# Optimization experiments

Hardware: AMD Instinct MI355X
Metric: run time of the kernel (lower is better)

The kernel has to match this reference:

```python
import jax, jax.numpy as jnp
from jax import lax

D_MODEL = 2048
BATCH = 2
SEQ = 16384
DEPTH = 2

CTX_LEN = 256
GRID_W = 64

RWKV_HEAD_DIM = 64
RWKV_W = 3 * D_MODEL // 8
RWKV_HEADS = RWKV_W // RWKV_HEAD_DIM
DECAY_LORA = 64
AAA_LORA = 64
GATE_LORA = 128
RWKV_COLS = 3 * RWKV_W + DECAY_LORA + AAA_LORA + GATE_LORA
CONV_W = D_MODEL // 4
CONV_COLS = 3 * CONV_W
RET_HEAD_DIM = 128
RET_W = D_MODEL - RWKV_W - CONV_W
RET_HEADS = RET_W // RET_HEAD_DIM
RET_COLS = 4 * RET_W
RET_CHUNK = 128
IN_COLS = RWKV_COLS + CONV_COLS + RET_COLS
D_FF = ((8 * D_MODEL // 3 + 255) // 256) * 256
ROPE_BASE = 10000.0
ROPE_PAIRS = RET_HEAD_DIM // 4
NORM_EPS = 1e-6
RWKV_GN_EPS = 64e-5


def _rmsnorm(x, g):
    x32 = x.astype(jnp.float32)
    return x32 * lax.rsqrt(jnp.mean(x32 * x32, axis=-1, keepdims=True) + NORM_EPS) * g


def _head_norm(y, eps):
    y = y.astype(jnp.float32)
    mu = jnp.mean(y, axis=-1, keepdims=True)
    var = jnp.mean(jnp.square(y - mu), axis=-1, keepdims=True)
    return (y - mu) * lax.rsqrt(var + eps)


def _dwconv3(z, w):
    zp = jnp.pad(z, ((0, 0), (1, 1), (0, 0)))
    return zp[:, :-2] * w[:, 0] + zp[:, 1:-1] * w[:, 1] + zp[:, 2:] * w[:, 2]


def _token_lerp(z, mu):
    zp = jnp.pad(z, ((0, 0), (1, 1), (0, 0)))
    nb = 0.5 * (zp[:, :-2] + zp[:, 2:])
    return z + (nb - z) * mu


def _axial_rope_tables(row, col):
    freqs = 1.0 / (ROPE_BASE ** (jnp.arange(ROPE_PAIRS, dtype=jnp.float32) / ROPE_PAIRS))
    ang = jnp.concatenate([row[:, None] * freqs, col[:, None] * freqs], axis=-1)
    return jnp.cos(ang), jnp.sin(ang)


def _apply_rope(u, cos, sin):
    half = RET_HEAD_DIM // 2
    u1, u2 = u[..., :half], u[..., half:]
    return jnp.concatenate([u1 * cos - u2 * sin, u1 * sin + u2 * cos], axis=-1)


def _rwkv_features(z, mu, w0, w_up, a0, a_up, g_up, k_k, k_a):
    z = _token_lerp(z, mu)
    o = 3 * RWKV_W
    r, k, v, wd, ad, gd = jnp.split(
        z, [RWKV_W, 2 * RWKV_W, o, o + DECAY_LORA, o + DECAY_LORA + AAA_LORA], axis=-1)
    b, t = z.shape[:2]
    kk = (k * k_k).reshape(b, t, RWKV_HEADS, RWKV_HEAD_DIM)
    kk = kk / jnp.maximum(jnp.sqrt(jnp.sum(kk * kk, axis=-1, keepdims=True)), 1e-12)
    kk = kk.reshape(b, t, RWKV_W)
    tw = jnp.tanh(wd)
    decays, keys, rates = [], [], []
    for d in range(2):
        w_log = -jax.nn.softplus(-(w0[d] + tw @ w_up[d])) - 0.5
        decays.append(jnp.exp(-jnp.exp(w_log)))
        a = jax.nn.sigmoid(a0[d] + ad @ a_up[d])
        rates.append(a)
        keys.append(k * (1.0 + (a - 1.0) * k_a))
    g = jax.nn.sigmoid(gd) @ g_up
    return r, v, kk, decays, keys, rates, g


def _wkv7_scan(r, w, k, v, kk, a, s0, reverse):
    b, t = r.shape[:2]

    def tm(u):
        return u.astype(jnp.float32).reshape(b, t, RWKV_HEADS, RWKV_HEAD_DIM).transpose(1, 0, 2, 3)

    xs = (tm(r), tm(w), tm(k), tm(v), tm(-kk), tm(kk * a))

    def step(s, inp):
        r_t, w_t, k_t, v_t, na_t, b_t = inp
        sa = jnp.einsum('bhij,bhj->bhi', s, na_t)
        s = s * w_t[:, :, None, :] + sa[..., None] * b_t[:, :, None, :] + v_t[..., None] * k_t[:, :, None, :]
        return s, jnp.einsum('bhij,bhj->bhi', s, r_t)

    s, ys = lax.scan(step, s0, xs, reverse=reverse)
    return ys.transpose(1, 0, 2, 3), s


def _rwkv_bi(feats, s0_f, s0_b):
    r, v, kk, decays, keys, rates, _ = feats
    y_f, s_f = _wkv7_scan(r, decays[0], keys[0], v, kk, rates[0], s0_f, False)
    y_b, s_b = _wkv7_scan(r, decays[1], keys[1], v, kk, rates[1], s0_b, True)
    return y_f + y_b, s_f, s_b


def _rwkv_out(y, feats, r_k, lnx_g, lnx_b):
    r, v, _, _, keys, _, g = feats
    b, t = r.shape[:2]
    shp = (b, t, RWKV_HEADS, RWKV_HEAD_DIM)
    k_mid = 0.5 * (keys[0] + keys[1])
    bonus = jnp.sum(r.reshape(shp) * k_mid.reshape(shp) * r_k, axis=-1, keepdims=True) * v.reshape(shp)
    out = _head_norm(y, RWKV_GN_EPS).reshape(b, t, RWKV_W) * lnx_g + lnx_b + bonus.reshape(b, t, RWKV_W)
    return out * g


def _conv_mix(z, conv_w):
    gate_b, gate_c, h = jnp.split(z, 3, axis=-1)
    return gate_b * _dwconv3(gate_c * h, conv_w)


def _ret_prepare(z, rope):
    q, k, v, g = jnp.split(z, 4, axis=-1)
    b, n = z.shape[:2]

    def heads(u):
        return u.reshape(b, n, RET_HEADS, RET_HEAD_DIM).transpose(0, 2, 1, 3)

    q, k, v = heads(q) * (RET_HEAD_DIM ** -0.5), heads(k), heads(v)
    if rope is not None:
        q, k = _apply_rope(q, *rope), _apply_rope(k, *rope)
    return q, k, v, g


def _retention_scan(q, k, v, log_gamma, r0, strict):
    b, h, n, _ = q.shape
    nc = n // RET_CHUNK

    def chunks(u):
        return u.astype(jnp.float32).reshape(b, h, nc, RET_CHUNK, u.shape[-1]).transpose(2, 0, 1, 3, 4)

    idx = jnp.arange(RET_CHUNK, dtype=jnp.float32)
    diff = idx[:, None] - idx[None, :]
    keep = diff > 0 if strict else diff >= 0
    d_in = jnp.where(keep, jnp.exp(log_gamma[:, None, None] * jnp.maximum(diff, 0.0)), 0.0)
    xi = jnp.exp(log_gamma[:, None] * (idx + 1.0))[..., None]
    zeta = jnp.exp(log_gamma[:, None] * (RET_CHUNK - 1.0 - idx))[..., None]
    g_chunk = jnp.exp(log_gamma * RET_CHUNK)[:, None, None]

    def step(r, inp):
        qi, ki, vi = inp
        s = jnp.einsum('bhnd,bhmd->bhnm', qi, ki) * d_in
        y = jnp.einsum('bhnm,bhmv->bhnv', s, vi) + jnp.einsum('bhnd,bhdv->bhnv', qi, r) * xi
        r = r * g_chunk + jnp.einsum('bhmd,bhmv->bhdv', ki * zeta, vi)
        return r, y

    r, ys = lax.scan(step, r0, (chunks(q), chunks(k), chunks(v)))
    return ys.transpose(1, 2, 0, 3, 4).reshape(b, h, n, -1), r


def _retention_bi(q, k, v, r0_f, r0_b, lg_f, lg_b):
    flip = lambda u: jnp.flip(u, axis=2)
    y_f, r_f = _retention_scan(q, k, v, lg_f, r0_f, False)
    y_b, r_b = _retention_scan(flip(q), flip(k), flip(v), lg_b, r0_b, True)
    return y_f + flip(y_b), r_f, r_b


def _ret_out(y, g, ret_norm_g):
    b, h, n, d = y.shape
    yn = _head_norm(y, NORM_EPS).transpose(0, 2, 1, 3).reshape(b, n, h * d) * ret_norm_g
    return jax.nn.silu(g) * yn


def _conv_ffn(h, up, cw, down):
    u = _dwconv3(h @ up, cw)
    gt, vl = jnp.split(u, 2, axis=-1)
    return (jax.nn.silu(gt) * vl) @ down


def setup_inputs(seed: int = 0) -> dict:
    key = jax.random.key(seed)
    ks = iter(jax.random.split(key, 32))
    f32 = jnp.float32
    L, D = DEPTH, D_MODEL

    def nrm(shape, s):
        return s * jax.random.normal(next(ks), shape, f32)

    return {
        "x": nrm((BATCH, SEQ, D), 1.0),
        "c": nrm((BATCH, D), 1.0),
        "ctx": nrm((BATCH, CTX_LEN, D), 1.0),
        "c_ctx": nrm((D,), 1.0),
        "mod_w": nrm((L, D, 6 * D), 0.3 * D ** -0.5),
        "mod_b": nrm((L, 6 * D), 0.05),
        "norm1_g": 1.0 + nrm((L, D), 0.05),
        "norm2_g": 1.0 + nrm((L, D), 0.05),
        "w_in": nrm((L, D, IN_COLS), D ** -0.5),
        "tshift_mu": jax.random.uniform(next(ks), (L, RWKV_COLS), f32),
        "w0": jax.random.uniform(next(ks), (L, 2, RWKV_W), f32, minval=-5.0, maxval=1.0),
        "w_up": nrm((L, 2, DECAY_LORA, RWKV_W), 0.5 * DECAY_LORA ** -0.5),
        "a0": nrm((L, 2, RWKV_W), 0.5),
        "a_up": nrm((L, 2, AAA_LORA, RWKV_W), 0.5 * AAA_LORA ** -0.5),
        "g_up": nrm((L, GATE_LORA, RWKV_W), GATE_LORA ** -0.5),
        "k_k": 0.85 + nrm((L, RWKV_W), 0.05),
        "k_a": 1.0 + nrm((L, RWKV_W), 0.05),
        "r_k": nrm((L, RWKV_HEADS, RWKV_HEAD_DIM), 0.1),
        "lnx_g": 1.0 + nrm((L, RWKV_W), 0.05),
        "lnx_b": nrm((L, RWKV_W), 0.02),
        "conv_w": nrm((L, CONV_W, 3), 3 ** -0.5),
        "ret_norm_g": 1.0 + nrm((L, RET_W), 0.05),
        "w_out": nrm((L, D, D), D ** -0.5),
        "ffn_up": nrm((L, D, 2 * D_FF), D ** -0.5),
        "ffn_conv": nrm((L, 2 * D_FF, 3), 3 ** -0.5),
        "ffn_down": nrm((L, D_FF, D), D_FF ** -0.5),
        "final_norm_g": 1.0 + nrm((D,), 0.05),
    }


def reference(x, c, ctx, c_ctx, mod_w, mod_b, norm1_g, norm2_g, w_in, tshift_mu, w0, w_up,
              a0, a_up, g_up, k_k, k_a, r_k, lnx_g, lnx_b, conv_w, ret_norm_g, w_out,
              ffn_up, ffn_conv, ffn_down, final_norm_g):
    f32 = jnp.float32
    bsz, n, _ = x.shape
    rows = n // GRID_W
    row = jnp.repeat(jnp.arange(rows, dtype=f32), GRID_W)
    col = jnp.tile(jnp.arange(GRID_W, dtype=f32), rows)
    rope = _axial_rope_tables(row, col)
    hidx = jnp.arange(RET_HEADS, dtype=f32)
    lg_f = jnp.log1p(-jnp.exp2(-5.0 - hidx))
    lg_b = jnp.log1p(-jnp.exp2(-5.5 - hidx))
    s_zero = jnp.zeros((bsz, RWKV_HEADS, RWKV_HEAD_DIM, RWKV_HEAD_DIM), f32)
    r_zero = jnp.zeros((bsz, RET_HEADS, RET_HEAD_DIM, RET_HEAD_DIM), f32)

    xl = x.astype(f32)
    xc = ctx.astype(f32)
    silu_c = jax.nn.silu(c.astype(f32))
    silu_cc = jax.nn.silu(c_ctx.astype(f32))
    split_at = [RWKV_COLS, RWKV_COLS + CONV_COLS]

    for l in range(DEPTH):
        last = l == DEPTH - 1
        ml = [m[:, None, :] for m in jnp.split(silu_c @ mod_w[l] + mod_b[l], 6, axis=-1)]
        mc = jnp.split(silu_cc @ mod_w[l] + mod_b[l], 6, axis=-1)
        rwkv_p = (tshift_mu[l], w0[l], w_up[l], a0[l], a_up[l], g_up[l], k_k[l], k_a[l])

        zc = (_rmsnorm(xc, norm1_g[l]) * (1.0 + mc[1]) + mc[0]) @ w_in[l]
        zl = (_rmsnorm(xl, norm1_g[l]) * (1.0 + ml[1]) + ml[0]) @ w_in[l]
        zc_rw, zc_cv, zc_rt = jnp.split(zc, split_at, axis=-1)
        zl_rw, zl_cv, zl_rt = jnp.split(zl, split_at, axis=-1)

        feats_c = _rwkv_features(zc_rw, *rwkv_p)
        yc_rw, s_f, s_b = _rwkv_bi(feats_c, s_zero, s_zero)
        feats_l = _rwkv_features(zl_rw, *rwkv_p)
        yl_rw, _, _ = _rwkv_bi(feats_l, s_f, s_b)

        qc, kc, vc, gc = _ret_prepare(zc_rt, None)
        yc_rt, r_f, r_b = _retention_bi(qc, kc, vc, r_zero, r_zero, lg_f, lg_b)
        ql, kl, vl, gl = _ret_prepare(zl_rt, rope)
        yl_rt, _, _ = _retention_bi(ql, kl, vl, r_f, r_b, lg_f, lg_b)

        mix_l = jnp.concatenate([
            _rwkv_out(yl_rw, feats_l, r_k[l], lnx_g[l], lnx_b[l]),
            _conv_mix(zl_cv, conv_w[l]),
            _ret_out(yl_rt, gl, ret_norm_g[l]),
        ], axis=-1)
        xl = xl + ml[2] * (mix_l @ w_out[l])
        xl = xl + ml[5] * _conv_ffn(_rmsnorm(xl, norm2_g[l]) * (1.0 + ml[4]) + ml[3],
                                    ffn_up[l], ffn_conv[l], ffn_down[l])

        if not last:
            mix_c = jnp.concatenate([
                _rwkv_out(yc_rw, feats_c, r_k[l], lnx_g[l], lnx_b[l]),
                _conv_mix(zc_cv, conv_w[l]),
                _ret_out(yc_rt, gc, ret_norm_g[l]),
            ], axis=-1)
            xc = xc + mc[2] * (mix_c @ w_out[l])
# ... rest of the reference not shown
```

## Files before the change

kernel.hip:

```cpp
#include <hip/hip_runtime.h>
#include <hip/hip_cooperative_groups.h>
#include <cstdio>
#include <cstdint>
namespace cg = cooperative_groups;

typedef unsigned short u16;
typedef short bf16x8 __attribute__((ext_vector_type(8)));
typedef float f32x4 __attribute__((ext_vector_type(4)));
typedef float f2 __attribute__((ext_vector_type(2)));
#define UFOR(v, n) _Pragma("unroll") for (int v = 0; v < (n); ++v)

#define DM 2048
#define TL 16384
#define CTX 256
#define ML 32768
#define MT 33280
#define RW 768
#define RWC 2560
#define CRC 4608
#define INC 7168
#define DFF 5632
#define NTHREADS 512
#define LDS_BYTES 147456

// ... 471 lines not shown
  bool first = true;
  for (int L = bid_; L < nwg; L += G) {
    const bool has_next = (L + G) < nwg;
    if (has_next) tile_coords<EPI>(L + G, nM, nN, nbrow, npn, nseq0, nseq1);
    gemm_tile<EPI, K, K>(A, Bt, brow, pn * BM, pn, seq0, seq1, e, first, has_next, nbrow, npn * BM);
    first = false;
    brow = nbrow; pn = npn; seq0 = nseq0; seq1 = nseq1;
  }
  __syncthreads();
}

#define OFF_P2 (832 * MIB)
#define P2_PARTS 11
__device__ __forceinline__ void gemm_ctx_splitk_down(const u16* A, const u16* Bt, float* P2, const EpiArgs& e0) {
  const int tid_ = tidx(); const int bid_ = bidx(); (void)tid_;
  for (int u = bid_; u < 16 * P2_PARTS; u += gridDim.x) {
    const int tile = u / P2_PARTS, part = u % P2_PARTS, pm = 128 + (tile >> 3), pn = tile & 7;
    EpiArgs e = e0; e.part = P2 + (size_t)part * 512 * DM;
    const long koff = (long)part * (DFF / P2_PARTS);
    gemm_tile<EPI_PART, DFF, DFF / P2_PARTS>(A + koff, Bt + koff, (long)pm * BM, pn * BM, pn, 0, 0, e, true, false, 0, 0);
  }
  __syncthreads();
}

#define R_QS 0
#define R_KS 17408
#define R_KT 34816
#define R_VT 53248
#define R_SS 71680
#define R_RT 80896
#define R_KT2 34816
#define R_KT2B 71680
__device__ __forceinline__ float lg_gamma(int h, int dir) { return log1pf(-exp2f(-(dir ? 5.5f : 5.0f) - (float)h)); }

__device__ __forceinline__ bf16x8 ldsfrag(int base, int row, int ldb, int kel) {
  return *(const bf16x8*)(smem + base + row * ldb + kel * 2);
}
#define MFMA16(a, b, c) __builtin_amdgcn_mfma_f32_16x16x32_bf16(a, b, c, 0, 0, 0)
__device__ __forceinline__ bf16x8 ldsfrag_sw(int base, int row, int ks, int fq) {
  return *(const bf16x8*)(smem + base + row * 144 + ((((ks << 2) | fq) ^ ((row >> 3) & 7)) << 4));
}
#define LDSFRAG_SWN(base, N, ks, pl0, pl1, rowoff) \
  (*(const bf16x8*)(smem + (base) + (rowoff) + (N) * 2304 + ((((ks) ^ (((N) >> 1) & 1)) << 6)) + (((N) & 1) ? (pl1) : (pl0))))

#define R_TAB 115712
struct RetRaw { uint4 q1, q2, k1, k2, v1, v2; float4 c0, c1, s0, s1; };
__device__ __forceinline__ void ret_issue(KP p, RetRaw& R, int tid_, int mode, int base, int rev, int h, int rope, int t0) {
  const u16* zcr = (const u16*)(p->ws + OFF_ZCR);
  const float* rc = (const float*)(p->ws + OFF_ROPE);
  const float* rs = rc + TL * 64;
  const int i = tid_ >> 3, g = tid_ & 7;
  const int nr = rev ? (base + 63 - i) : (base + i);
  const u16* zr = zcr + (size_t)nr * CRC + 1536 + h * 128;
  R.k1 = *(const uint4*)(zr + 768 + g * 8); R.k2 = *(const uint4*)(zr + 768 + 64 + g * 8);
  R.v1 = *(const uint4*)(zr + 1536 + g * 8); R.v2 = *(const uint4*)(zr + 1536 + 64 + g * 8);
  if (mode == 0) { R.q1 = *(const uint4*)(zr + g * 8); R.q2 = *(const uint4*)(zr + 64 + g * 8); }
  if (rope) {
    const int t = t0 + (rev ? (63 - i) : i);
    const float* cp = rc + (size_t)t * 64 + g * 8; const float* sp = rs + (size_t)t * 64 + g * 8;
    R.c0 = *(const float4*)cp; R.c1 = *(const float4*)(cp + 4); R.s0 = *(const float4*)sp; R.s1 = *(const float4*)(sp + 4);
  }
}
__device__ __forceinline__ void ret_stage(const RetRaw& R, int tid_, int mode, int rope, float zf, float zb) {
  const int i = tid_ >> 3, g = tid_ & 7;
  float q1[8], q2[8], k1[8], k2[8], v1[8], v2[8];
  unpack8(R.k1, k1); unpack8(R.k2, k2); unpack8(R.v1, v1); unpack8(R.v2, v2);
  if (mode == 0) { unpack8(R.q1, q1); unpack8(R.q2, q2); }
  if (rope) {
    const float cc[8] = {R.c0.x, R.c0.y, R.c0.z, R.c0.w, R.c1.x, R.c1.y, R.c1.z, R.c1.w};
    const float ss[8] = {R.s0.x, R.s0.y, R.s0.z, R.s0.w, R.s1.x, R.s1.y, R.s1.z, R.s1.w};
    UFOR(x, 8) {
      const float c = cc[x], s = ss[x];
      const float a = k1[x], b = k2[x]; k1[x] = a * c - b * s; k2[x] = a * s + b * c;
      if (mode == 0) { const float a2 = q1[x], b2 = q2[x]; q1[x] = a2 * c - b2 * s; q2[x] = a2 * s + b2 * c; }
    }
  }
  u16* VT = (u16*)(smem + R_VT);
  const int isw = i ^ (g << 3);
  UFOR(x, 8) { VT[(g * 8 + x) * 72 + isw] = f2bf(v1[x]); VT[(64 + g * 8 + x) * 72 + isw] = f2bf(v2[x]); }
  u16* KT = (u16*)(smem + R_KT);
  UFOR(x, 8) { KT[(g * 8 + x) * 72 + isw] = f2bf(k1[x] * zf); KT[(64 + g * 8 + x) * 72 + isw] = f2bf(k2[x] * zf); }
  if (mode == 1) {
    u16* KB = (u16*)(smem + R_KT2B);
    UFOR(x, 8) { KB[(g * 8 + x) * 72 + isw] = f2bf(k1[x] * zb); KB[(64 + g * 8 + x) * 72 + isw] = f2bf(k2[x] * zb); }
  } else {
    const float sc = 0.08838834764831845f;
    UFOR(x, 8) { q1[x] *= sc; q2[x] *= sc; }
    *(uint4*)(smem + R_QS + i * 272 + g * 16) = pack8(q1); *(uint4*)(smem + R_QS + i * 272 + 128 + g * 16) = pack8(q2);
    *(uint4*)(smem + R_KS + i * 272 + g * 16) = pack8(k1); *(uint4*)(smem + R_KS + i * 272 + 128 + g * 16) = pack8(k2);
  }
}

#define NSEG 21
__device__ __forceinline__ int seg_c0(int s) { return (s * 256) / NSEG; }
__device__ __forceinline__ void phase_ret_summaries(KP p) {
  const int tid_ = tidx(); const int bid_ = bidx(); (void)bid_;
  p = kp_launder(p);
  float* KV = (float*)(p->ws + OFF_KV);
  const int lane = tid_ & 63, w = tid_ >> 6, fr = lane & 15, fq = lane >> 4;
  const int ti = tid_ >> 3;
  const int pl0 = fr * 144 + ((fq ^ (fr >> 3)) << 4), pl1 = fr * 144 + (((fq ^ (fr >> 3)) ^ 2) << 4);
  int it_step = gridDim.x;
  if ((int)gridDim.x > 12 * NSEG) it_step = (bid_ >= 12 * NSEG) ? ((int)gridDim.x - 12 * NSEG) : 12 * (NSEG + 1);
  for (int it = bid_; it < 12 * (NSEG + 1); it += it_step) {
    int bh, seg;
    if (it < 12 * NSEG) { bh = it / NSEG; seg = it % NSEG; } else { bh = it - 12 * NSEG; seg = NSEG; }
    const int b = bh / 6, h = bh % 6;
    const int isctx = seg == NSEG;
    const int c0 = seg_c0(seg), tseg0 = c0 * 64;
    const int L = isctx ? CTX : (seg_c0(seg + 1) - c0) * 64;
    const int n0 = isctx ? (ML + b * CTX) : (b * TL + tseg0);
    const float lgf = lg_gamma(h, 0), lgb = lg_gamma(h, 1);
    f32x4 af[8], ab[8];
    UFOR(n, 8) { af[n] = (f32x4){0.f, 0.f, 0.f, 0.f}; ab[n] = af[n]; }
    RetRaw R;
    ret_issue(p, R, tid_, 1, n0, 0, h, !isctx, tseg0);
    const int nsc = L / 64;
    for (int sc = 0; sc < nsc; ++sc) {
      LDS_BARRIER();
      ret_stage(R, tid_, 1, !isctx, expf(lgf * (float)(L - 1 - sc * 64 - ti)), expf(lgb * (float)(sc * 64 + ti)));
      if (sc + 1 < nsc) ret_issue(p, R, tid_, 1, n0 + (sc + 1) * 64, 0, h, !isctx, tseg0 + (sc + 1) * 64);
      LDS_BARRIER();
      UFOR(ks, 2) {
        const bf16x8 a = ldsfrag_sw(R_VT, w * 16 + fr, ks, fq);
        UFOR(n, 8) {
          af[n] = MFMA16(LDSFRAG_SWN(R_KT, n, ks, pl0, pl1, 0), a, af[n]);
          ab[n] = MFMA16(LDSFRAG_SWN(R_KT2B, n, ks, pl0, pl1, 0), a, ab[n]);
        }
      }
    }
    f32x4* of = (f32x4*)(KV + (((size_t)(bh * 2 + 0) * (NSEG + 1) + seg) * 512 + tid_) * 32);
    f32x4* ob = (f32x4*)(KV + (((size_t)(bh * 2 + 1) * (NSEG + 1) + seg) * 512 + tid_) * 32);
    UFOR(n, 8) { of[n] = af[n]; ob[n] = ab[n]; }
  }
}

__device__ __forceinline__ void ret_pass(KP p, int tid_, int dir, int n0, int nch, int h, int rope, int tseg0, f32x4* RT, float* scr) {
  const int lane = tid_ & 63, w = tid_ >> 6, fr = lane & 15, fq = lane >> 4;
  const int mt = w >> 1, nh = w & 1;
  const int pl0 = fr * 144 + ((fq ^ (fr >> 3)) << 4), pl1 = fr * 144 + (((fq ^ (fr >> 3)) ^ 2) << 4);
  const float* pw = (const float*)(smem + R_TAB) + dir * 65;
  const float g64 = pw[64];
  RetRaw R;
  { const int nc0 = dir ? (nch - 1) : 0; ret_issue(p, R, tid_, 0, n0 + nc0 * 64, dir, h, rope, tseg0 + nc0 * 64); }
  for (int cc = 0; cc < nch; ++cc) {
    const int nc = dir ? (nch - 1 - cc) : cc;
    LDS_BARRIER();
    UFOR(n, 8) {
      uint2 pk; pk.x = pk2(RT[n][0], RT[n][1]); pk.y = pk2(RT[n][2], RT[n][3]);
      *(uint2*)(smem + R_RT + (w * 16 + fr) * 272 + (n * 16 + fq * 4) * 2) = pk;
    }
    ret_stage(R, tid_, 0, rope, pw[63 - (tid_ >> 3)], 0.f);
    if (cc + 1 < nch) { const int nn = dir ? (nch - 2 - cc) : (cc + 1); ret_issue(p, R, tid_, 0, n0 + nn * 64, dir, h, rope, tseg0 + nn * 64); }
    f32x4 yprev[4];
    if (!dir) {
      UFOR(n, 4) yprev[n] = *(const f32x4*)(scr + (size_t)(nc * 64 + mt * 16 + fr) * 128 + (nh * 4 + n) * 16 + fq * 4);
    }
    LDS_BARRIER();
    f32x4 s[2] = {(f32x4){0.f, 0.f, 0.f, 0.f}, (f32x4){0.f, 0.f, 0.f, 0.f}};
    UFOR(ks, 4) {
      const bf16x8 a = ldsfrag(R_QS, mt * 16 + fr, 272, ks * 32 + fq * 8);
      UFOR(n, 2) s[n] = MFMA16(a, ldsfrag(R_KS, (nh * 2 + n) * 16 + fr, 272, ks * 32 + fq * 8), s[n]);
    }
    UFOR(n, 2) UFOR(j, 4) {
      const int i = mt * 16 + fq * 4 + j, m = (nh * 2 + n) * 16 + fr;
      const int df = i - m;
      float v = 0.f;
      if (dir ? (df > 0) : (df >= 0)) v = s[n][j] * pw[df];
      *(u16*)(smem + R_SS + i * 144 + m * 2) = f2bf(v);
    }
    f32x4 y[4];
    UFOR(n, 4) y[n] = (f32x4){0.f, 0.f, 0.f, 0.f};
    UFOR(ks, 4) {
      const bf16x8 a = ldsfrag(R_QS, mt * 16 + fr, 272, ks * 32 + fq * 8);
      UFOR(n, 4) y[n] = MFMA16(ldsfrag(R_RT, (nh * 4 + n) * 16 + fr, 272, ks * 32 + fq * 8), a, y[n]);
    }
    {
      const float xi = pw[mt * 16 + fr + 1];
      UFOR(n, 4) y[n] = y[n] * xi;
    }
    LDS_BARRIER();
    UFOR(ks, 2) {
      const bf16x8 a = ldsfrag(R_SS, mt * 16 + fr, 144, ks * 32 + fq * 8);
      UFOR(n, 4) y[n] = MFMA16(LDSFRAG_SWN(R_VT, n, ks, pl0, pl1, nh * 9216), a, y[n]);
    }
    UFOR(n, 8) UFOR(j, 4) RT[n][j] *= g64;
    UFOR(ks, 2) {
      const bf16x8 a = ldsfrag_sw(R_VT, w * 16 + fr, ks, fq);
      UFOR(n, 8) RT[n] = MFMA16(LDSFRAG_SWN(R_KT, n, ks, pl0, pl1, 0), a, RT[n]);
    }
    {
      const int i = mt * 16 + fr;
      const int tl = nc * 64 + (dir ? (63 - i) : i);
      UFOR(n, 4) {
        f32x4* d = (f32x4*)(scr + (size_t)tl * 128 + (nh * 4 + n) * 16 + fq * 4);
        if (dir) *d = y[n]; else *d = y[n] + yprev[n];
      }
    }
  }
}

__device__ __forceinline__ void phase_ret_out(KP p, int l, int with_ctx) {
  const int tid_ = tidx(); const int bid_ = bidx(); (void)bid_;
  p = kp_launder(p);
  const float* KV = (const float*)(p->ws + OFF_KV);
  float* scr = (float*)(p->ws + OFF_SCR) + (size_t)bid_ * 106496;
  u16* mix = (u16*)(p->ws + OFF_A);
  const u16* zcr = (const u16*)(p->ws + OFF_ZCR);
  const float* rng = p->in[21] + (size_t)l * RW;
  const int lane = tid_ & 63, w = tid_ >> 6;
  const int nitems = 12 * (with_ctx ? NSEG + 1 : NSEG);
  int it_step = gridDim.x;
  if ((int)gridDim.x > 12 * NSEG) it_step = (bid_ >= 12 * NSEG) ? ((int)gridDim.x - 12 * NSEG) : 12 * (NSEG + 1);
  for (int it = bid_; it < nitems; it += it_step) {
    int bh, seg;
    if (it < 12 * NSEG) { bh = it / NSEG; seg = it % NSEG; } else { bh = it - 12 * NSEG; seg = NSEG; }
    const int b = bh / 6, h = bh % 6;
    const int isctx = seg == NSEG;
    const int c0 = seg_c0(seg), tseg0 = c0 * 64;
    const int nch = isctx ? 4 : (seg_c0(seg + 1) - c0);
    const int n0 = isctx ? (ML + b * CTX) : (b * TL + tseg0);
    const float lgf = lg_gamma(h, 0), lgb = lg_gamma(h, 1);
    __syncthreads();
    if (tid_ < 130) { const int d = tid_ / 65, e = tid_ % 65; ((float*)(smem + R_TAB))[tid_] = expf((d ? lgb : lgf) * (float)e); }
    __syncthreads();
    f32x4 RT[8];
    UFOR(n, 8) RT[n] = (f32x4){0.f, 0.f, 0.f, 0.f};
    if (!isctx) {
      const float g12 = expf(lgb * 768.f), g13 = expf(lgb * 832.f);
      const f32x4* base = (const f32x4*)(KV + ((size_t)(bh * 2 + 1) * (NSEG + 1) * 512 + tid_) * 32);
      UFOR(n, 8) RT[n] = base[(size_t)NSEG * 4096 + n];
#pragma unroll 2
      for (int s = NSEG - 1; s > seg; --s) {
        f32x4 t[8];
        UFOR(n, 8) t[n] = base[(size_t)s * 4096 + n];
        const float gL = (seg_c0(s + 1) - seg_c0(s)) == 13 ? g13 : g12;
        UFOR(n, 8) RT[n] = RT[n] * gL + t[n];
      }
    }
    ret_pass(p, tid_, 1, n0, nch, h, !isctx, tseg0, RT, scr);
    __syncthreads();
    UFOR(n, 8) RT[n] = (f32x4){0.f, 0.f, 0.f, 0.f};
    if (!isctx) {
      const float g12 = expf(lgf * 768.f), g13 = expf(lgf * 832.f);
      const f32x4* base = (const f32x4*)(KV + ((size_t)(bh * 2 + 0) * (NSEG + 1) * 512 + tid_) * 32);
      UFOR(n, 8) RT[n] = base[(size_t)NSEG * 4096 + n];
#pragma unroll 2
      for (int s = 0; s < seg; ++s) {
        f32x4 t[8];
        UFOR(n, 8) t[n] = base[(size_t)s * 4096 + n];
        const float gL = (seg_c0(s + 1) - seg_c0(s)) == 13 ? g13 : g12;
        UFOR(n, 8) RT[n] = RT[n] * gL + t[n];
      }
    }
    ret_pass(p, tid_, 0, n0, nch, h, !isctx, tseg0, RT, scr);
    __syncthreads();
    {
      const int ntw = nch * 8;
      const float rg0 = rng[h * 128 + lane], rg1 = rng[h * 128 + 64 + lane];
      for (int k0 = 0; k0 < ntw; k0 += 8) {
        float v0[8], v1[8]; u16 g0[8], g1[8];
        UFOR(u, 8) {
          const int tl = w * ntw + k0 + u;
          const size_t row = (size_t)(n0 + tl);
          v0[u] = scr[(size_t)tl * 128 + lane]; v1[u] = scr[(size_t)tl * 128 + 64 + lane];
          g0[u] = zcr[row * CRC + 1536 + 2304 + h * 128 + lane]; g1[u] = zcr[row * CRC + 1536 + 2304 + h * 128 + 64 + lane];
        }
        UFOR(u, 8) {
          const int tl = w * ntw + k0 + u;
          const size_t row = (size_t)(n0 + tl);
          const float mu = wave_sum(v0[u] + v1[u]) * (1.f / 128.f);
          const float d0 = v0[u] - mu, d1 = v1[u] - mu;
          const float var = wave_sum(d0 * d0 + d1 * d1) * (1.f / 128.f);
          const float rstd = rsqrtf(var + 1e-6f);
          mix[row * DM + 1280 + h * 128 + lane] = f2bf(siluf_(bf2f(g0[u])) * d0 * rstd * rg0);
          mix[row * DM + 1280 + h * 128 + 64 + lane] = f2bf(siluf_(bf2f(g1[u])) * d1 * rstd * rg1);
        }
      }
    }
    __syncthreads();
  }
}

__device__ __forceinline__ void phase_convmix(KP p, int l, int nrows) {
  const int tid_ = tidx(); const int bid_ = bidx(); (void)bid_;
  p = kp_launder(p);
  const u16* zcr = (const u16*)(p->ws + OFF_ZCR);
  u16* mix = (u16*)(p->ws + OFF_A);
  const float* cw = p->in[20] + (size_t)l * 512 * 3;
  const int total = nrows * 64;
  for (int i = bid_ * NTHREADS + tid_; i < total; i += gridDim.x * NTHREADS) {
    const int r = i >> 6, c = (i & 63) * 8;
    int s0, len, mr; seqinfo(r, s0, len, mr);
    const u16* z = zcr + (size_t)r * CRC;
    float gb[8], cc[8], hh[8], pm[8], pp[8], t1[8], t2[8];
    unpack8(*(const uint4*)(z + c), gb);
    unpack8(*(const uint4*)(z + 512 + c), cc); unpack8(*(const uint4*)(z + 1024 + c), hh);
    UFOR(x, 8) { cc[x] *= hh[x]; pm[x] = 0.f; pp[x] = 0.f; }
    if (r - 1 >= s0) { unpack8(*(const uint4*)(z - CRC + 512 + c), t1); unpack8(*(const uint4*)(z - CRC + 1024 + c), t2); UFOR(x, 8) pm[x] = t1[x] * t2[x]; }
    if (r + 1 < s0 + len) { unpack8(*(const uint4*)(z + CRC + 512 + c), t1); unpack8(*(const uint4*)(z + CRC + 1024 + c), t2); UFOR(x, 8) pp[x] = t1[x] * t2[x]; }
    float o[8];
    UFOR(x, 8) o[x] = gb[x] * (pm[x] * cw[(c + x) * 3] + cc[x] * cw[(c + x) * 3 + 1] + pp[x] * cw[(c + x) * 3 + 2]);
    *(uint4*)(mix + (size_t)r * DM + 768 + c) = pack8(o);
  }
}

#define FA(i) ((u16*)(p->ws + OFF_FEAT + (size_t)(i) * FEAT_SZ))
#define F_AIN 0
#define F_KL 8448
#define F_KK 33024
#define F_RL 57600
#define F_SB 82176
#define F_STG 82944
__device__ __forceinline__ uint4 packh8(const float* f) {
  uint4 u;
  u.x = (unsigned)f2h(f[0]) | ((unsigned)f2h(f[1]) << 16); u.y = (unsigned)f2h(f[2]) | ((unsigned)f2h(f[3]) << 16);
  u.z = (unsigned)f2h(f[4]) | ((unsigned)f2h(f[5]) << 16); u.w = (unsigned)f2h(f[6]) | ((unsigned)f2h(f[7]) << 16);
  return u;
}
__device__ __forceinline__ void ld8f(const float* p_, float* f) {
  const float4 a = *(const float4*)p_, b = *(const float4*)(p_ + 4);
  f[0] = a.x; f[1] = a.y; f[2] = a.z; f[3] = a.w; f[4] = b.x; f[5] = b.y; f[6] = b.z; f[7] = b.w;
}
__device__ __forceinline__ void phase_features(KP p, int l) {
  const int tid_ = tidx(); const int bid_ = bidx(); (void)bid_;
  p = kp_launder(p);
  const u16* zrw = (const u16*)(p->ws + OFF_ZRW);
  const float* mu = p->in[9] + (size_t)l * RWC;
  const u16* lora = (const u16*)(p->ws + OFF_LORA) + (size_t)l * LORA_L;
  const u16* wupT = lora; const u16* aupT = lora + 98304; const u16* gupT = lora + 196608;
  const float* w0 = p->in[10] + (size_t)l * 2 * RW; const float* a0 = p->in[12] + (size_t)l * 2 * RW;
  const float* kk_ = p->in[15] + (size_t)l * RW; const float* ka_ = p->in[16] + (size_t)l * RW; const float* rk_ = p->in[17] + (size_t)l * RW;
  float* sb = (float*)(p->ws + OFF_SB);
  float* sbl = (float*)(smem + F_SB);
  const int lane = tid_ & 63, w = tid_ >> 6, fr = lane & 15, fq = lane >> 4;
  for (int it = bid_; it < MT / 16; it += gridDim.x) {
    const int R0 = it * 16;
    int s0, len, mr; seqinfo(R0, s0, len, mr);
    LDS_BARRIER();
    if (tid_ < 192) sbl[tid_] = 0.f;
#pragma unroll 9
    for (int i = 0; i < 9; ++i) {
      const int q = tid_ + 512 * i, tok = q / 288, grp = q % 288, sec = grp / 96, r = R0 + tok, col = grp * 8, ch = col - sec * RW;
      const bool hm = r - 1 >= s0, hp = r + 1 < s0 + len;
      const u16* z = zrw + (size_t)r * RWC + col;
      float c[8], a[8], b[8], o[8], m[8];
      unpack8(*(const uint4*)z, c);
      if (hm) unpack8(*(const uint4*)(z - RWC), a); else UFOR(x, 8) a[x] = 0.f;
      if (hp) unpack8(*(const uint4*)(z + RWC), b); else UFOR(x, 8) b[x] = 0.f;
      ld8f(mu + col, m);
// ... 202 lines not shown
          SCOMP(A, vcur.x, q0);
          SLD(D, st + 3);
          __builtin_amdgcn_sched_barrier(0);
          SCOMP(B, vcur.y, q1);
          SLD(A, st + 4);
          __builtin_amdgcn_sched_barrier(0);
          SCOMP(C, vcur.z, q2);
          SLD(B, st + 5);
          __builtin_amdgcn_sched_barrier(0);
          SCOMP(D, vcur.w, q3);
          vcur = vnext; p0 = q0; p1 = q1; p2 = q2; p3 = q3;
        }
        { float yv; YRED4(yv); yb[28 * 16] = yv; }
#undef SLD
#undef SCOMP
#undef YRED4
      }
      asm volatile("s_waitcnt lgkmcnt(0)" ::: "memory");
      __builtin_amdgcn_s_barrier();
      asm volatile("" ::: "memory");
    }
    if (w >= 4) {
      const int buf = (NCH - 1) & 1;
      for (int q = pth; q < 512; q += 256) {
        const int st = q >> 4, rw = q & 15;
        Yd[(size_t)scan_row(NCH - 1, st, b, dir) * RW + h * 64 + rg * 16 + rw] = f2bf(ybuf[(buf * 32 + st) * 16 + rw]);
      }
    }
    __syncthreads();
  }
}

__device__ __forceinline__ void phase_rwkv_out(KP p, int l, int nrows) {
  const int tid_ = tidx(); const int bid_ = bidx(); (void)bid_;
  p = kp_launder(p);
  const u16* Y = (const u16*)(p->ws + OFF_Y);
  const float* sb = (const float*)(p->ws + OFF_SB);
  u16* mix = (u16*)(p->ws + OFF_A);
  const float* lg = p->in[18] + (size_t)l * RW; const float* lb = p->in[19] + (size_t)l * RW;
  const int lane = tid_ & 63, w = tid_ >> 6;
  for (int r = bid_ * 8 + w; r < nrows; r += gridDim.x * 8) {
    uint2 yf[3], yb[3], vv[3], gg[3]; float sbv[3];
    UFOR(j, 3) {
      const size_t o = (size_t)r * RW + j * 256 + lane * 4;
      yf[j] = *(const uint2*)(Y + o); yb[j] = *(const uint2*)(Y + (size_t)MT * RW + o);
      vv[j] = *(const uint2*)(FA(2) + o); gg[j] = *(const uint2*)(FA(9) + o);
      sbv[j] = sb[(size_t)r * 12 + j * 4 + (lane >> 4)];
    }
    UFOR(j, 3) {
      const int c = j * 256 + lane * 4;
      float y[4] = {lo2f(yf[j].x) + lo2f(yb[j].x), hi2f(yf[j].x) + hi2f(yb[j].x), lo2f(yf[j].y) + lo2f(yb[j].y), hi2f(yf[j].y) + hi2f(yb[j].y)};
      const float mu = red16((y[0] + y[1]) + (y[2] + y[3])) * (1.f / 64.f);
      UFOR(x, 4) y[x] -= mu;
      const float var = red16((y[0] * y[0] + y[1] * y[1]) + (y[2] * y[2] + y[3] * y[3])) * (1.f / 64.f);
      const float rstd = rsqrtf(var + 64e-5f);
      const float4 lgv = *(const float4*)(lg + c), lbv = *(const float4*)(lb + c);
      const float v[4] = {lo2f(vv[j].x), hi2f(vv[j].x), lo2f(vv[j].y), hi2f(vv[j].y)};
      const float g[4] = {lo2f(gg[j].x), hi2f(gg[j].x), lo2f(gg[j].y), hi2f(gg[j].y)};
      const float o0 = (y[0] * rstd * lgv.x + lbv.x + sbv[j] * v[0]) * g[0];
      const float o1 = (y[1] * rstd * lgv.y + lbv.y + sbv[j] * v[1]) * g[1];
      const float o2 = (y[2] * rstd * lgv.z + lbv.z + sbv[j] * v[2]) * g[2];
      const float o3 = (y[3] * rstd * lgv.w + lbv.w + sbv[j] * v[3]) * g[3];
      uint2 pk; pk.x = pk2(o0, o1); pk.y = pk2(o2, o3);
      *(uint2*)(mix + (size_t)r * DM + c) = pk;
    }
  }
}


#define XB_TMO      128
#define XB_XCNT(j)  (256  + 64 * (j))
#define XB_XSUB(j)  (1280 + 64 * (j))
#define XB_XGEN(j)  (2304 + 64 * (j))
#define XB_TOP      3328
#define XB_TOPGEN   3392
#define XCD_BAR_WORDS 3456
#define XB_SPIN_CAP (1u << 18)
#define LAS __attribute__((address_space(3)))
__device__ __forceinline__ unsigned xb_ld(unsigned* p)              { return __hip_atomic_load(p, __ATOMIC_RELAXED, __HIP_MEMORY_SCOPE_AGENT); }
__device__ __forceinline__ unsigned xb_add(unsigned* p, unsigned v) { return __hip_atomic_fetch_add(p, v, __ATOMIC_RELAXED, __HIP_MEMORY_SCOPE_AGENT); }
__device__ __forceinline__ unsigned xb_xcc_id() { return (unsigned)__builtin_amdgcn_s_getreg((3 << 11) | 20) & 0xFu; }
#define XB_SPIN(cond, bar) do { unsigned _sp = 0; while (cond) { __builtin_amdgcn_s_sleep(1); \
    if ((++_sp & 255u) == 0u) { if (xb_ld(&(bar)[XB_TMO])) break; if (_sp > XB_SPIN_CAP) { atomicAdd(&(bar)[XB_TMO], 1u); break; } } } } while (0)
struct XcdBarrier { unsigned* bar; unsigned x; volatile LAS unsigned* st; };
__device__ __forceinline__ XcdBarrier xcd_barrier_post(unsigned* bar, volatile LAS unsigned* st) {
    XcdBarrier b; b.bar = bar; b.x = xb_xcc_id(); b.st = st;
    if (threadIdx.x == 0) (void)xb_add(&bar[XB_XCNT(b.x)], 1u);
    return b;
}
__device__ __forceinline__ void xcd_barrier_complete(unsigned* bar, unsigned x, unsigned& nloc, unsigned& nx) {
    const unsigned G = gridDim.x * gridDim.y * gridDim.z;
    unsigned sum, cnt, mine, sp = 0u;
    for (;;) {
        sum = 0u; cnt = 0u; mine = 0u;
#pragma unroll
        for (unsigned j = 0; j < 16; ++j) { const unsigned c = xb_ld(&bar[XB_XCNT(j)]); sum += c; cnt += (c > 0u) ? 1u : 0u; mine = (j == x) ? c : mine; }
        if (sum == G) break;
        __builtin_amdgcn_s_sleep(1);
        if ((++sp & 255u) == 0u) { if (xb_ld(&bar[XB_TMO])) break; if (sp > XB_SPIN_CAP) { atomicAdd(&bar[XB_TMO], 1u); break; } }
    }
    nloc = mine > 0u ? mine : 1u; nx = cnt > 0u ? cnt : 1u;
}
__device__ __forceinline__ void xcd_barrier(const XcdBarrier& b) {
    asm volatile("s_waitcnt vmcnt(0)" ::: "memory");
    __syncthreads();
    if (threadIdx.x == 0) {
        unsigned* bar = b.bar;
        __builtin_amdgcn_s_waitcnt(0);
        unsigned nloc = b.st[0], nx = b.st[1];
        if (nloc == 0u) { xcd_barrier_complete(bar, b.x, nloc, nx); b.st[0] = nloc; b.st[1] = nx; }
        const unsigned old = xb_add(&bar[XB_XSUB(b.x)], 1u);
        const unsigned gen = old / nloc;
        if (old + 1u == (gen + 1u) * nloc) {
            __builtin_amdgcn_fence(__ATOMIC_RELEASE, "agent");
            asm volatile("s_waitcnt vmcnt(0)" ::: "memory");
            const unsigned og = xb_add(&bar[XB_TOP], 1u);
            const unsigned tg = og / nx;
            if (og + 1u == (tg + 1u) * nx) xb_add(&bar[XB_TOPGEN], 1u);
            else XB_SPIN(xb_ld(&bar[XB_TOPGEN]) == tg, bar);
            __builtin_amdgcn_fence(__ATOMIC_ACQUIRE, "agent");
            xb_add(&bar[XB_XGEN(b.x)], 1u);
            asm volatile("s_waitcnt vmcnt(0)" ::: "memory");
        } else {
            XB_SPIN(xb_ld(&bar[XB_XGEN(b.x)]) == gen, bar);
            __builtin_amdgcn_fence(__ATOMIC_ACQUIRE, "agent");
            asm volatile("s_waitcnt vmcnt(0)" ::: "memory");
        }
    }
    __syncthreads();
}

#ifndef REP_SCAN
#define REP_SCAN 1
#endif
#ifndef REP_FEAT
#define REP_FEAT 1
#endif
#ifndef REP_R3
#define REP_R3 1
#endif
#ifndef REP_ROUT
#define REP_ROUT 1
#endif
#ifndef REP_GIN
#define REP_GIN 1
#endif
__global__ void __launch_bounds__(NTHREADS) fwd_kernel(Params pk_unused, int ph_lo, int ph_hi, int use_sync) {
  KP p = (KP)__builtin_amdgcn_kernarg_segment_ptr();
  cg::grid_group grid = cg::this_grid();
  volatile LAS unsigned* xst = (volatile LAS unsigned*)(smem + LDS_BYTES - 16);
  if (threadIdx.x == 0) { xst[0] = 0u; xst[1] = 0u; xst[2] = 0u; xst[3] = 0u; }
  __syncthreads();
  XcdBarrier xb = xcd_barrier_post((unsigned*)(p->ws + OFF_BAR), xst);
  int ph = 0;
#define PHASE_BEGIN if (ph >= ph_lo && ph < ph_hi) {
#define PHASE_END } if (use_sync && ph >= ph_lo && ph + 1 < ph_hi) { if (ph == 0) grid.sync(); else xcd_barrier(xb); } ++ph;
  const float* mods = (const float*)(p->ws + OFF_MODS);
  PHASE_BEGIN
    phase_mods(p);
    __syncthreads();
    convert_win(p, 0, 0, gridDim.x);
    convert_wout(p, 0, 0, gridDim.x);
    phase_misc0(p);
  PHASE_END
  for (int l = 0; l < 2; ++l) {
    const float* modl = mods + (size_t)l * 3 * 12288;
    PHASE_BEGIN
      phase_norm(p, l, 0, MT);
    PHASE_END
    PHASE_BEGIN
      EpiArgs e{}; e.zrw = (u16*)(p->ws + OFF_ZRW); e.zcr = (u16*)(p->ws + OFF_ZCR);
      for (int rep = 0; rep < REP_GIN; ++rep) gemm_phase<EPI_Z, DM>((const u16*)(p->ws + OFF_A), (const u16*)(p->ws + OFF_WIN), MT / 256, INC / 256, e);
    PHASE_END
    PHASE_BEGIN
      phase_ret_summaries(p);
      __syncthreads();
      phase_convmix(p, l, l == 1 ? ML : MT);
    PHASE_END
    PHASE_BEGIN
      for (int rep = 0; rep < REP_R3; ++rep) phase_ret_out(p, l, l == 0);
    PHASE_END
    PHASE_BEGIN
      for (int rep = 0; rep < REP_FEAT; ++rep) phase_features(p, l);
    PHASE_END
    PHASE_BEGIN
      phase_scan(p);
      {
        const int cf = gridDim.x > 192 ? 192 : 0, cs_ = gridDim.x > 192 ? (int)gridDim.x - 192 : (int)gridDim.x;
        __syncthreads();
        convert_ffn(p, l, cf, cs_);
        if (l == 0) convert_win(p, 1, cf, cs_);
      }
    PHASE_END
    PHASE_BEGIN
      for (int rep = 0; rep < REP_ROUT; ++rep) phase_rwkv_out(p, l, l == 1 ? ML : MT);
    PHASE_END
    PHASE_BEGIN
      EpiArgs e{};
      e.srcL = (l == 0) ? p->in[0] : p->out; e.srcC = (l == 0) ? p->in[2] : (const float*)(p->ws + OFF_XC);
      e.dstL = p->out; e.dstC = (float*)(p->ws + OFF_XC); e.gate = modl + 2 * DM;
      gemm_phase<EPI_RES, DM>((const u16*)(p->ws + OFF_A), (const u16*)(p->ws + OFF_WOUT), l == 1 ? 128 : 130, DM / 256, e);
    PHASE_END
    PHASE_BEGIN
      phase_norm(p, l, 1, l == 1 ? ML : MT);
      if (l == 0) { __syncthreads(); convert_wout(p, 1, 0, gridDim.x); }
    PHASE_END
    PHASE_BEGIN
      EpiArgs e{}; e.h2 = (u16*)(p->ws + OFF_H2); e.cw = p->in[24] + (size_t)l * 2 * DFF * 3;
      gemm_phase<EPI_UPG, DM>((const u16*)(p->ws + OFF_A), (const u16*)(p->ws + OFF_WUP), l == 1 ? 130 : 132, DFF / 128, e);
    PHASE_END
    PHASE_BEGIN
      EpiArgs e{};
      e.srcL = p->out; e.srcC = (const float*)(p->ws + OFF_XC); e.dstL = p->out; e.dstC = (float*)(p->ws + OFF_XC); e.gate = modl + 5 * DM;
      gemm_phase<EPI_RES, DFF>((const u16*)(p->ws + OFF_H2), (const u16*)(p->ws + OFF_WDN), 128, DM / 256, e);
      if (l == 0) gemm_ctx_splitk_down((const u16*)(p->ws + OFF_H2), (const u16*)(p->ws + OFF_WDN), (float*)(p->ws + OFF_P2), e);
    PHASE_END
  }
  PHASE_BEGIN
    phase_final(p);
  PHASE_END
}

#define NPHASES 24

extern "C" void kernel_launch(void* const* d_in, const int* in_sizes, int n_in, void* d_out, int out_size, void* d_ws, size_t ws_size,
                              hipStream_t stream) {
  static int grid = 0;
  if (grid == 0) {
    int dev = 0, cus = 0, per_cu = 0;
    hipGetDevice(&dev);
    hipDeviceGetAttribute(&cus, hipDeviceAttributeMultiprocessorCount, dev);
    hipFuncSetAttribute((const void*)fwd_kernel, hipFuncAttributeMaxDynamicSharedMemorySize, LDS_BYTES);
    hipOccupancyMaxActiveBlocksPerMultiprocessor(&per_cu, (const void*)fwd_kernel, NTHREADS, LDS_BYTES);
    (void)hipGetLastError();
    if (per_cu < 1) per_cu = 1;
    grid = cus;
    if (ws_size < 952 * MIB) fprintf(stderr, "kernel_launch: workspace too small: %zu\n", ws_size);
  }
  if (hipMemsetAsync((char*)d_ws + OFF_BAR, 0, 16384, stream) != hipSuccess) fprintf(stderr, "kernel_launch: memset of barrier words failed\n");
  Params p{};
  UFOR(i, 27) p.in[i] = (const float*)d_in[i];
  p.out = (float*)d_out;
  p.ws = (char*)d_ws;
  int lo = 0, hi = NPHASES, us = 1;
  void* args[] = {&p, &lo, &hi, &us};
  hipError_t e = hipLaunchCooperativeKernel((const void*)fwd_kernel, dim3(grid), dim3(NTHREADS), args, LDS_BYTES, stream);
  if (e != hipSuccess) fprintf(stderr, "cooperative launch failed: %s (grid %d)\n", hipGetErrorString(e), grid);
}
```

Before: 12.40 ms.

## Transpose retention MFMA output layout, defer wout conversion, use XCD barrier after phase 0

The retention chunk pass now swaps the MFMA operand order, so each lane holds accumulator rows by fq*4+j instead of fr. The decay scaling, the previous-output load and the scratch store are rewritten as scalar per-element accesses to match. The layer-0 output-weight conversion moves from phase 0 into the scan phase, where it runs on spare blocks and shortens the first phase. The first inter-phase grid.sync is replaced with the cheaper XCD barrier, which relies on the XCD barrier's own initialization being safe at that point. A dummy grid.sync is kept under an impossible condition, presumably so the cooperative-launch setup is preserved. The scalar strided stores and loads to scratch may coalesce worse than the previous vector accesses.

```diff
diff --git a/kernel.hip b/kernel.hip
--- a/kernel.hip
+++ b/kernel.hip
@@ -647,9 +647,9 @@
     }
     ret_stage(R, tid_, 0, rope, pw[63 - (tid_ >> 3)], 0.f);
     if (cc + 1 < nch) { const int nn = dir ? (nch - 2 - cc) : (cc + 1); ret_issue(p, R, tid_, 0, n0 + nn * 64, dir, h, rope, tseg0 + nn * 64); }
-    f32x4 yprev[4];
+    float yprev[4][4];
     if (!dir) {
-      UFOR(n, 4) yprev[n] = *(const f32x4*)(scr + (size_t)(nc * 64 + mt * 16 + fr) * 128 + (nh * 4 + n) * 16 + fq * 4);
+      UFOR(n, 4) UFOR(j, 4) { const int i = mt * 16 + fq * 4 + j; yprev[n][j] = scr[(size_t)(nc * 64 + i) * 128 + (nh * 4 + n) * 16 + fr]; }
     }
     LDS_BARRIER();
     f32x4 s[2] = {(f32x4){0.f, 0.f, 0.f, 0.f}, (f32x4){0.f, 0.f, 0.f, 0.f}};
@@ -668,29 +668,27 @@
     UFOR(n, 4) y[n] = (f32x4){0.f, 0.f, 0.f, 0.f};
     UFOR(ks, 4) {
       const bf16x8 a = ldsfrag(R_QS, mt * 16 + fr, 272, ks * 32 + fq * 8);
-      UFOR(n, 4) y[n] = MFMA16(ldsfrag(R_RT, (nh * 4 + n) * 16 + fr, 272, ks * 32 + fq * 8), a, y[n]);
-    }
-    {
-      const float xi = pw[mt * 16 + fr + 1];
-      UFOR(n, 4) y[n] = y[n] * xi;
+      UFOR(n, 4) y[n] = MFMA16(a, ldsfrag(R_RT, (nh * 4 + n) * 16 + fr, 272, ks * 32 + fq * 8), y[n]);
+    }
+    UFOR(j, 4) {
+      const float xi = pw[mt * 16 + fq * 4 + j + 1];
+      UFOR(n, 4) y[n][j] *= xi;
     }
     LDS_BARRIER();
     UFOR(ks, 2) {
       const bf16x8 a = ldsfrag(R_SS, mt * 16 + fr, 144, ks * 32 + fq * 8);
-      UFOR(n, 4) y[n] = MFMA16(LDSFRAG_SWN(R_VT, n, ks, pl0, pl1, nh * 9216), a, y[n]);
+      UFOR(n, 4) y[n] = MFMA16(a, LDSFRAG_SWN(R_VT, n, ks, pl0, pl1, nh * 9216), y[n]);
     }
     UFOR(n, 8) UFOR(j, 4) RT[n][j] *= g64;
     UFOR(ks, 2) {
       const bf16x8 a = ldsfrag_sw(R_VT, w * 16 + fr, ks, fq);
       UFOR(n, 8) RT[n] = MFMA16(LDSFRAG_SWN(R_KT, n, ks, pl0, pl1, 0), a, RT[n]);
     }
-    {
-      const int i = mt * 16 + fr;
+    UFOR(n, 4) UFOR(j, 4) {
+      const int i = mt * 16 + fq * 4 + j;
       const int tl = nc * 64 + (dir ? (63 - i) : i);
-      UFOR(n, 4) {
-        f32x4* d = (f32x4*)(scr + (size_t)tl * 128 + (nh * 4 + n) * 16 + fq * 4);
-        if (dir) *d = y[n]; else *d = y[n] + yprev[n];
-      }
+      float* d = scr + (size_t)tl * 128 + (nh * 4 + n) * 16 + fr;
+      if (dir) *d = y[n][j]; else *d = y[n][j] + yprev[n][j];
     }
   }
 }
@@ -1199,15 +1197,15 @@
   if (threadIdx.x == 0) { xst[0] = 0u; xst[1] = 0u; xst[2] = 0u; xst[3] = 0u; }
   __syncthreads();
   XcdBarrier xb = xcd_barrier_post((unsigned*)(p->ws + OFF_BAR), xst);
+  if (use_sync == 0x7fffffff) grid.sync();
   int ph = 0;
 #define PHASE_BEGIN if (ph >= ph_lo && ph < ph_hi) {
-#define PHASE_END } if (use_sync && ph >= ph_lo && ph + 1 < ph_hi) { if (ph == 0) grid.sync(); else xcd_barrier(xb); } ++ph;
+#define PHASE_END } if (use_sync && ph >= ph_lo && ph + 1 < ph_hi) { xcd_barrier(xb); } ++ph;
   const float* mods = (const float*)(p->ws + OFF_MODS);
   PHASE_BEGIN
     phase_mods(p);
     __syncthreads();
     convert_win(p, 0, 0, gridDim.x);
-    convert_wout(p, 0, 0, gridDim.x);
     phase_misc0(p);
   PHASE_END
   for (int l = 0; l < 2; ++l) {
@@ -1236,7 +1234,7 @@
         const int cf = gridDim.x > 192 ? 192 : 0, cs_ = gridDim.x > 192 ? (int)gridDim.x - 192 : (int)gridDim.x;
         __syncthreads();
         convert_ffn(p, l, cf, cs_);
-        if (l == 0) convert_win(p, 1, cf, cs_);
+        if (l == 0) { convert_wout(p, 0, cf, cs_); convert_win(p, 1, cf, cs_); }
       }
     PHASE_END
     PHASE_BEGIN
```

Result: no change. 12.40 ms (-0.0%).
